# Optimization experiments

Measured on AMD Instinct MI355X. Metric: run time of the kernel, lower is better.

The kernel has to match this reference:

```python
"""Hybrid bidirectional encoder block: parallel short gated convolution (LFM2/Hymba style)
and Conformer convolution module branches, Griffin-style per-channel sigmoid merge, one output
projection, adaLN conditioning, pre-RMSNorm, plain residual, final RMSNorm.

Inputs:  x (BATCH, SEQ, D_MODEL) float32, c (BATCH, D_MODEL) float32, plus parameters.
Output:  (BATCH, SEQ, D_MODEL).
"""
import jax, jax.numpy as jnp
from jax import lax
import numpy as np

D_MODEL = 1024
BATCH = 8
SEQ = 4096
DEPTH = 1

W_A = 1024
W_B = 1024
K_A = 3
K_B = 31
EPS = 1e-6
SPLIT_SIZES = (W_A, W_A, W_A, W_A, W_B, W_B, W_B, D_MODEL, D_MODEL)
D_IN = sum(SPLIT_SIZES)


def rms_norm(x, gain):
    xf = x.astype(jnp.float32)
    y = xf * lax.rsqrt(jnp.mean(xf * xf, axis=-1, keepdims=True) + EPS)
    return (y * gain.astype(jnp.float32)).astype(x.dtype)


def layer_norm(x, gain, bias):
    xf = x.astype(jnp.float32)
    mu = jnp.mean(xf, axis=-1, keepdims=True)
    var = jnp.mean(jnp.square(xf - mu), axis=-1, keepdims=True)
    y = (xf - mu) * lax.rsqrt(var + EPS)
    return (y * gain.astype(jnp.float32) + bias.astype(jnp.float32)).astype(x.dtype)


def depthwise_conv_centred(u, w):
    """u: (B, S, C), w: (K, C) with K odd; zero-padded centred depthwise convolution over S."""
    k, ch = w.shape
    pad = (k - 1) // 2
    return lax.conv_general_dilated(
        u, w[:, None, :].astype(u.dtype), window_strides=(1,), padding=[(pad, pad)],
        dimension_numbers=("NWC", "WIO", "NWC"), feature_group_count=ch)


def split_columns(p):
    idx = np.cumsum(np.array(SPLIT_SIZES))[:-1].tolist()
    return jnp.split(p, idx, axis=-1)


def setup_inputs(seed: int = 0) -> dict:
    key = jax.random.key(seed)
    ks = jax.random.split(key, 20)
    f32 = jnp.float32

    def nrm(k, shape, scale):
        return jax.random.normal(k, shape, f32) * scale

    L, D = DEPTH, D_MODEL
    return {
        "x": nrm(ks[0], (BATCH, SEQ, D), 1.0),
        "c": nrm(ks[1], (BATCH, D), 1.0),
        "norm_gain": 1.0 + nrm(ks[2], (L, D), 0.02),
        "w_ada": nrm(ks[3], (L, D, 3 * D), 0.5 * D ** -0.5),
        "b_ada": nrm(ks[4], (L, 3 * D), 0.02),
        "w_in": nrm(ks[5], (L, D, D_IN), D ** -0.5),
        "b_merge": nrm(ks[6], (L, 2 * D), 0.02),
        "conv_a_w": nrm(ks[7], (L, K_A, W_A), K_A ** -0.5),
        "w_out_a": nrm(ks[8], (L, W_A, D), W_A ** -0.5),
        "conv_b_w": nrm(ks[9], (L, K_B, W_B), K_B ** -0.5),
        "conv_b_bias": nrm(ks[10], (L, W_B), 0.02),
        "ln_b_gain": 1.0 + nrm(ks[11], (L, W_B), 0.02),
        "ln_b_bias": nrm(ks[12], (L, W_B), 0.02),
        "w_out_b": nrm(ks[13], (L, W_B, D), W_B ** -0.5),
        "b_out_b": nrm(ks[14], (L, D), 0.02),
        "w_o": nrm(ks[15], (L, D, D), D ** -0.5),
        "final_gain": 1.0 + nrm(ks[16], (D,), 0.02),
    }


def reference(x, c, norm_gain, w_ada, b_ada, w_in, b_merge, conv_a_w, w_out_a,
              conv_b_w, conv_b_bias, ln_b_gain, ln_b_bias, w_out_b, b_out_b, w_o,
              final_gain):
    c_act = jax.nn.silu(c)
    for l in range(DEPTH):
        mod = c_act @ w_ada[l] + b_ada[l]
        shift, scale, gate = jnp.split(mod, 3, axis=-1)
        h = rms_norm(x, norm_gain[l]) * (1.0 + scale[:, None, :]) + shift[:, None, :]

        proj = h @ w_in[l]
        b_a, c_a, v_a, z_a, a_b, g_b, z_b, m_a, m_b = split_columns(proj)
        bm_a, bm_b = jnp.split(b_merge[l], 2, axis=-1)

        y_a = b_a * depthwise_conv_centred(c_a * v_a, conv_a_w[l])
        y_a = (y_a * jax.nn.silu(z_a)) @ w_out_a[l]

        u_b = a_b * jax.nn.sigmoid(g_b)
        u_b = depthwise_conv_centred(u_b, conv_b_w[l]) + conv_b_bias[l]
        u_b = jax.nn.silu(layer_norm(u_b, ln_b_gain[l], ln_b_bias[l]))
        y_b = (u_b * jax.nn.silu(z_b)) @ w_out_b[l] + b_out_b[l]

        merged = jax.nn.sigmoid(m_a + bm_a) * y_a + jax.nn.sigmoid(m_b + bm_b) * y_b
        x = x + gate[:, None, :] * (merged @ w_o[l])
    return rms_norm(x, final_gain)
```

## Files before the change

### kernel.hip

```cpp
#include <hip/hip_runtime.h>
#include <hip/hip_cooperative_groups.h>
#include <cstdio>
namespace cg = cooperative_groups;

#ifndef N_LAUNCHES
#define N_LAUNCHES 1
#endif

#define LAS __attribute__((address_space(3)))
typedef unsigned short bf16_t;
typedef short bf16x8 __attribute__((ext_vector_type(8)));
typedef float f32x4 __attribute__((ext_vector_type(4)));
typedef unsigned u32x4 __attribute__((ext_vector_type(4)));
typedef unsigned u32x2 __attribute__((ext_vector_type(2)));

constexpr int D = 1024, NBATCH = 8, SEQ = 4096, M = NBATCH * SEQ, DIN = 9216;
constexpr float EPS = 1e-6f;
constexpr int LDS_BYTES = 131072;

constexpr size_t WS_W1T = 0;
constexpr size_t WS_WAB = WS_W1T + (size_t)DIN * D * 2;
constexpr size_t WS_WOT = WS_WAB + (size_t)2 * D * D * 2;
constexpr size_t WS_MOD = WS_WOT + (size_t)D * D * 2;
constexpr size_t WS_ACT = WS_MOD + 131072;
constexpr size_t SLOT = (size_t)M * D * 2;
constexpr size_t WS_END = WS_ACT + 7 * SLOT;

__device__ __forceinline__ float bflo(unsigned u) { return __uint_as_float(u << 16); }
__device__ __forceinline__ float bfhi(unsigned u) { return __uint_as_float(u & 0xffff0000u); }
__device__ __forceinline__ unsigned cvt_pk_bf16(float lo, float hi) { unsigned r; asm("v_cvt_pk_bf16_f32 %0, %1, %2" : "=v"(r) : "v"(lo), "v"(hi)); return r; }
__device__ __forceinline__ float sigm(float x) { return __builtin_amdgcn_rcpf(1.0f + __builtin_amdgcn_exp2f(-1.44269504f * x)); }
__device__ __forceinline__ float silu(float x) { return x * sigm(x); }
__device__ __forceinline__ void unpack8(const u32x4 v, float (&f)[8]) {
    f[0] = bflo(v.x); f[1] = bfhi(v.x); f[2] = bflo(v.y); f[3] = bfhi(v.y); f[4] = bflo(v.z); f[5] = bfhi(v.z); f[6] = bflo(v.w); f[7] = bfhi(v.w);
}
__device__ __forceinline__ u32x4 pack8(const float (&f)[8]) {
    u32x4 o; o.x = cvt_pk_bf16(f[0], f[1]); o.y = cvt_pk_bf16(f[2], f[3]); o.z = cvt_pk_bf16(f[4], f[5]); o.w = cvt_pk_bf16(f[6], f[7]); return o;
}
__device__ __forceinline__ float wave_sum(float v) {
#pragma unroll
    for (int o = 1; o < 64; o <<= 1) v += __shfl_xor(v, o);
    return v;
}
__device__ __forceinline__ float half_sum(float v) {
#pragma unroll
    for (int o = 1; o < 32; o <<= 1) v += __shfl_xor(v, o);
    return v;
}

namespace pg8 {
constexpr int BM = 256, BK = 64, HALF = 128, HTB = HALF * BK * 2, STAGE_BYTES = 8 * HTB, NXCD = 8, WGM = 8;
__host__ __device__ __forceinline__ int lds_byte(int r, int c) { const int st = (r >> 4) * 2 + (c >> 5), rr = r & 15, cc = c & 31, ob = rr * 64 + cc * 2; return st * 1024 + (ob ^ (((ob >> 9) & 1) << 5)); }
__host__ __device__ __forceinline__ void stage_rc(int b, int& R, int& C) { const int st = b / 1024, sb = b % 1024, swz = sb ^ (((sb >> 9) & 1) << 5); R = (st >> 1) * 16 + swz / 64; C = (st & 1) * 32 + (swz % 64) / 2; }
__host__ __device__ __forceinline__ int perm32(int rho) { const int n = rho >> 4, i = rho & 15; return 8 * (i >> 2) + 4 * n + (i & 3); }

struct Unit { int pm, pn; };
struct Gemm { const bf16_t* A; const bf16_t* Bt; int M, N, K; };

struct StaticOrder {
    int nM, nN, nwg, G, c;
    __device__ void init(int M_, int N_, int G_, int c_) { nM = M_ / BM; nN = N_ / BM; nwg = nM * nN; G = G_; c = c_; }
    __device__ bool map(long L, Unit& u) const {
        if (L >= nwg) return false;
        int wgid = (int)L; { const int q = nwg / NXCD, r = nwg % NXCD, xcd = wgid % NXCD, off = wgid / NXCD; wgid = (xcd < r ? xcd * (q + 1) : r * (q + 1) + (xcd - r) * q) + off; }
        const int nig = WGM * nN, gid = wgid / nig, fm = gid * WGM, gsz = (nM - fm) < WGM ? (nM - fm) : WGM;
        u.pm = fm + ((wgid % nig) % gsz); u.pn = (wgid % nig) / gsz; return true;
    }
    __device__ bool next(int i, Unit& u) const { return map((long)i * G + c, u); }
    __device__ __forceinline__ void a_ready(const Unit&) const {}
    __device__ __forceinline__ void done(const Unit&) const {}
};
struct PairOrder : StaticOrder {
    __device__ bool next(int i, Unit& u) const {
        const int j = i >> 1, h = i & 1;
        if (!map((long)j * G + c, u)) return false;
        u.pm += h * nM; u.pn += h * nN; return true;
    }
};

template <class Epi, class Sched>
__device__ __forceinline__ void gemm_phase(LAS unsigned char* lds, const Gemm g, const Sched& S, const Epi& E) {
    const int tid = threadIdx.x, wid = __builtin_amdgcn_readfirstlane(tid >> 6), lane = tid & 63, wr = wid >> 2, wc = wid & 3, fr = lane & 15, fq = lane >> 4;
    const int K = g.K, nt = K / BK;
    unsigned voffA[2], voffB[2];
#pragma unroll
    for (int i = 0; i < 2; ++i) { int R, C; stage_rc(tid * 16 + i * 8192, R, C); const int Rb = Epi::PERM ? ((R & ~31) + perm32(R & 31)) : R;
        voffA[i] = (unsigned)(R * K + C) * 2u; voffB[i] = (unsigned)(Rb * K + C) * 2u; }
    const size_t kstep = (size_t)(BK * 2);
    const size_t hstep = (size_t)HALF * K * 2;
    const size_t tstep = 2 * hstep;
    const unsigned ldsw = (unsigned)wid * 1024u;
    const int aoff = lds_byte(wr * 64 + fr, fq * 8), boff = lds_byte(wc * 32 + fr, fq * 8);
#define PG8_SA(b, h) (((b) * 2 + (h)) * HTB)
#define PG8_SB(b, h) ((4 + (b) * 2 + (h)) * HTB)
#define PG8_STAGE(bufoff, gbase, voff) do { _Pragma("unroll") for (int _i = 0; _i < 2; ++_i) \
        __builtin_amdgcn_global_load_lds((const unsigned*)((const char*)(gbase) + (voff)[_i]), (LAS unsigned*)(lds + (bufoff) + ldsw + _i * 8192), 16, 0, 0); } while (0)
#define PG8_LDA(dst, b, h) do { _Pragma("unroll") for (int m = 0; m < 4; ++m) _Pragma("unroll") for (int k = 0; k < 2; ++k) dst[m][k] = *(const LAS bf16x8*)(lds + PG8_SA(b, h) + aoff + m * 2048 + k * 1024); } while (0)
#define PG8_LDB(dst, b, h) do { _Pragma("unroll") for (int n = 0; n < 2; ++n) _Pragma("unroll") for (int k = 0; k < 2; ++k) dst[n][k] = *(const LAS bf16x8*)(lds + PG8_SB(b, h) + boff + n * 2048 + k * 1024); } while (0)
#define PG8_MMA(ai, bj, At, Bt) do { __builtin_amdgcn_s_setprio(1); _Pragma("unroll") for (int m = 0; m < 4; ++m) _Pragma("unroll") for (int n = 0; n < 2; ++n) _Pragma("unroll") for (int k = 0; k < 2; ++k) \
        acc[ai][bj][m][n] = __builtin_amdgcn_mfma_f32_16x16x32_bf16(Bt[n][k], At[m][k], acc[ai][bj][m][n], 0, 0, 0); __builtin_amdgcn_s_setprio(0); } while (0)
#define PG8_WAIT_V(n) asm volatile("s_waitcnt vmcnt(" #n ")" ::: "memory")
#define PG8_WAIT_L(n) asm volatile("s_waitcnt lgkmcnt(" #n ")" ::: "memory")
#define PG8_BAR __builtin_amdgcn_s_barrier()
#define PG8_SCHED __builtin_amdgcn_sched_barrier(0)
    Unit cur, nxt; int ui = 0;
    if (!S.next(0, cur)) return;
    f32x4 acc[2][2][4][2];
#pragma unroll
    for (int a = 0; a < 2; ++a)
#pragma unroll
        for (int b = 0; b < 2; ++b)
#pragma unroll
            for (int m = 0; m < 4; ++m)
#pragma unroll
                for (int n = 0; n < 2; ++n) acc[a][b][m][n] = (f32x4){0.f, 0.f, 0.f, 0.f};
    bf16x8 At[4][2], B0[2][2], B1[2][2];
    const char* cA = (const char*)g.A + (size_t)cur.pm * tstep; const char* cB = (const char*)g.Bt + (size_t)cur.pn * tstep;
    S.a_ready(cur);
    PG8_STAGE(PG8_SB(0, 0), cB, voffB); PG8_STAGE(PG8_SA(0, 0), cA, voffA); PG8_STAGE(PG8_SB(0, 1), cB + hstep, voffB); PG8_STAGE(PG8_SA(0, 1), cA + hstep, voffA);
    if (wr == 1) PG8_BAR;
    PG8_WAIT_V(4); PG8_BAR;
    PG8_STAGE(PG8_SB(1, 0), cB + kstep, voffB); PG8_STAGE(PG8_SA(1, 0), cA + kstep, voffA); PG8_STAGE(PG8_SB(1, 1), cB + hstep + kstep, voffB);
    PG8_WAIT_V(6); PG8_BAR;
    for (;;) {
        const bool has_next = S.next(ui + 1, nxt);
        const char* nA = has_next ? (const char*)g.A + (size_t)nxt.pm * tstep : cA; const char* nB = has_next ? (const char*)g.Bt + (size_t)nxt.pn * tstep : cB;
        for (int t = 0; t < nt; t += 2) {
            const bool last = (t == nt - 2);
            const char* a1 = cA + (size_t)(t + 1) * kstep;
            const char* a2 = last ? nA : cA + (size_t)(t + 2) * kstep; const char* b2 = last ? nB : cB + (size_t)(t + 2) * kstep;
            const char* a3 = a2 + kstep; const char* b3 = b2 + kstep;
            if (last && has_next) S.a_ready(nxt);
            PG8_LDB(B0, 0, 0); PG8_SCHED; PG8_LDA(At, 0, 0); PG8_STAGE(PG8_SA(1, 1), a1 + hstep, voffA);
            PG8_WAIT_L(8); PG8_BAR; PG8_WAIT_L(0); PG8_MMA(0, 0, At, B0); PG8_BAR; PG8_SCHED;
            PG8_LDB(B1, 0, 1); PG8_STAGE(PG8_SB(0, 0), b2, voffB);
            PG8_BAR; PG8_WAIT_L(0); PG8_MMA(0, 1, At, B1); PG8_BAR;
            PG8_LDA(At, 0, 1); PG8_STAGE(PG8_SA(0, 0), a2, voffA);
            PG8_BAR; PG8_WAIT_L(0); PG8_MMA(1, 0, At, B0); PG8_BAR; PG8_SCHED;
            PG8_STAGE(PG8_SB(0, 1), b2 + hstep, voffB);
            PG8_WAIT_V(6); PG8_BAR; PG8_MMA(1, 1, At, B1); PG8_BAR;
            PG8_LDB(B0, 1, 0); PG8_SCHED; PG8_LDA(At, 1, 0); PG8_STAGE(PG8_SA(0, 1), a2 + hstep, voffA);
            PG8_WAIT_L(8); PG8_BAR; PG8_WAIT_L(0); PG8_MMA(0, 0, At, B0); PG8_BAR; PG8_SCHED;
            PG8_LDB(B1, 1, 1); PG8_STAGE(PG8_SB(1, 0), b3, voffB);
            PG8_BAR; PG8_WAIT_L(0); PG8_MMA(0, 1, At, B1); PG8_BAR;
            PG8_LDA(At, 1, 1); PG8_STAGE(PG8_SA(1, 0), a3, voffA);
            PG8_BAR; PG8_WAIT_L(0); PG8_MMA(1, 0, At, B0); PG8_BAR; PG8_SCHED;
            PG8_STAGE(PG8_SB(1, 1), b3 + hstep, voffB);
            PG8_WAIT_V(6); PG8_BAR; PG8_MMA(1, 1, At, B1); PG8_BAR;
        }
        E(acc, cur, wr, wc, fr, fq); S.done(cur);
        if (!has_next) break;
#pragma unroll
        for (int a = 0; a < 2; ++a)
#pragma unroll
            for (int b = 0; b < 2; ++b)
#pragma unroll
                for (int m = 0; m < 4; ++m)
#pragma unroll
                    for (int n = 0; n < 2; ++n) acc[a][b][m][n] = (f32x4){0.f, 0.f, 0.f, 0.f};
        cur = nxt; cA = nA; cB = nB; ++ui;
    }
    PG8_WAIT_V(0);
    if (wr == 0) PG8_BAR;
    PG8_BAR;
#undef PG8_SA
#undef PG8_SB
#undef PG8_STAGE
#undef PG8_LDA
#undef PG8_LDB
#undef PG8_MMA
#undef PG8_WAIT_V
#undef PG8_WAIT_L
#undef PG8_BAR
#undef PG8_SCHED
}
}


struct Epi1 {
    static constexpr bool PERM = true;
    bf16_t* act;
    template <int MODE> __device__ __forceinline__ void pair(const f32x4 (&acc)[2][2][4][2], bf16_t* O, int row0, int col0) const {
#pragma unroll
        for (int ai = 0; ai < 2; ++ai)
#pragma unroll
            for (int m = 0; m < 4; ++m) {
                float r[8];
#pragma unroll
                for (int n = 0; n < 2; ++n)
#pragma unroll
                    for (int j = 0; j < 4; ++j) { const float a = acc[ai][0][m][n][j], b = acc[ai][1][m][n][j];
                        r[4 * n + j] = MODE == 0 ? a * b : (MODE == 1 ? a * silu(b) : a * sigm(b)); }
                *(u32x4*)(O + (size_t)(row0 + ai * 128 + m * 16) * D + col0) = pack8(r);
            }
    }
    template <int MODE> __device__ __forceinline__ void single(const f32x4 (&acc)[2][2][4][2], bf16_t* O, int row0, int col0) const {
#pragma unroll
        for (int bj = 0; bj < 2; ++bj)
#pragma unroll
            for (int ai = 0; ai < 2; ++ai)
#pragma unroll
                for (int m = 0; m < 4; ++m) {
                    float r[8];
#pragma unroll
                    for (int j = 0; j < 4; ++j) { const float v0 = acc[ai][bj][m][0][j], v1 = acc[ai][bj][m][1][j];
                        r[j] = MODE == 0 ? silu(v0) : v0; r[4 + j] = MODE == 0 ? silu(v1) : v1; }
                    *(u32x4*)(O + (size_t)(row0 + ai * 128 + m * 16) * D + col0 + bj * 128) = pack8(r);
                }
    }
    __device__ __forceinline__ void operator()(const f32x4 (&acc)[2][2][4][2], const pg8::Unit& u, int wr, int wc, int fr, int fq) const {
        const int row0 = u.pm * 256 + wr * 64 + fr, tile = u.pn;
        if (tile < 24) {
            const int grp = tile >> 3, col0 = 128 * (tile & 7) + wc * 32 + 8 * fq;
            if (grp == 0) pair<0>(acc, act + 1 * (SLOT / 2), row0, col0);
            else if (grp == 1) pair<1>(acc, act + 2 * (SLOT / 2), row0, col0);
            else pair<2>(acc, act + 4 * (SLOT / 2), row0, col0);
        } else {
            const int t2 = tile - 24, g2 = t2 >> 2, col0 = 256 * (t2 & 3) + wc * 32 + 8 * fq;
            if (g2 == 0) single<0>(acc, act + 3 * (SLOT / 2), row0, col0);
            else single<1>(acc, act + (4 + g2) * (SLOT / 2), row0, col0);
        }
    }
};

struct EpiY {
    static constexpr bool PERM = true;
    bf16_t* Y;
    __device__ __forceinline__ void operator()(const f32x4 (&acc)[2][2][4][2], const pg8::Unit& u, int wr, int wc, int fr, int fq) const {
        const int row0 = u.pm * 256 + wr * 64 + fr, col0 = (u.pn & 3) * 256 + wc * 32 + 8 * fq;
#pragma unroll
        for (int bj = 0; bj < 2; ++bj)
#pragma unroll
            for (int ai = 0; ai < 2; ++ai)
#pragma unroll
                for (int m = 0; m < 4; ++m) {
                    float r[8];
#pragma unroll
                    for (int j = 0; j < 4; ++j) { r[j] = acc[ai][bj][m][0][j]; r[4 + j] = acc[ai][bj][m][1][j]; }
                    *(u32x4*)(Y + (size_t)(row0 + ai * 128 + m * 16) * D + col0 + bj * 128) = pack8(r);
                }
    }
};
struct EpiF {
    static constexpr bool PERM = false;
    float* out;
    __device__ __forceinline__ void operator()(const f32x4 (&acc)[2][2][4][2], const pg8::Unit& u, int wr, int wc, int fr, int fq) const {
        const int row0 = u.pm * 256 + wr * 64 + fr, col0 = u.pn * 256 + wc * 32 + 4 * fq;
#pragma unroll
        for (int ai = 0; ai < 2; ++ai)
#pragma unroll
            for (int m = 0; m < 4; ++m) { float* rowp = out + (size_t)(row0 + ai * 128 + m * 16) * D + col0;
#pragma unroll
                for (int bj = 0; bj < 2; ++bj)
#pragma unroll
                    for (int n = 0; n < 2; ++n) *(f32x4*)(rowp + bj * 128 + n * 16) = acc[ai][bj][m][n]; }
    }
};

__device__ __forceinline__ int w1_srccol(int nc) {
    const int tile = nc >> 8, within = nc & 255;
    if (tile < 24) { const int grp = tile >> 3, half = within >> 7, ch = 128 * (tile & 7) + (within & 127);
        const int split = grp == 0 ? (half ? 2 : 1) : (grp == 1 ? (half ? 3 : 0) : (half ? 5 : 4));
        return split * 1024 + ch; }
    const int t2 = tile - 24;
    return (6 + (t2 >> 2)) * 1024 + 256 * (t2 & 3) + within;
}
__device__ __forceinline__ void transpose_item(const float* W, int ldw, int srccol0, bf16_t* WT, int row0, int k0, LAS float* scr, int lane) {
#pragma unroll 8
    for (int i = 0; i < 32; ++i) { const int kk = 2 * i + (lane >> 5); scr[kk * 33 + (lane & 31)] = W[(size_t)(k0 + kk) * ldw + srccol0 + (lane & 31)]; }
    asm volatile("s_waitcnt lgkmcnt(0)" ::: "memory");
    const int c = lane & 7;
#pragma unroll
    for (int j = 0; j < 4; ++j) { const int n = (lane >> 3) + 8 * j; const LAS float* s = scr + (8 * c) * 33 + n;
        u32x4 o; o.x = cvt_pk_bf16(s[0 * 33], s[1 * 33]); o.y = cvt_pk_bf16(s[2 * 33], s[3 * 33]); o.z = cvt_pk_bf16(s[4 * 33], s[5 * 33]); o.w = cvt_pk_bf16(s[6 * 33], s[7 * 33]);
        *(u32x4*)(WT + (size_t)(row0 + n) * D + k0 + 8 * c) = o; }
    asm volatile("s_waitcnt lgkmcnt(0)" ::: "memory");
}
__device__ __forceinline__ void p0_phase(LAS unsigned char* lds, const float* c, const float* w_ada, const float* b_ada, const float* w_in, const float* w_out_a, const float* w_out_b,
                                         const float* w_o, unsigned char* ws, int G) {
    const int tid = threadIdx.x, lane = tid & 63, wave = tid >> 6;
    float* mod = (float*)(ws + WS_MOD);
    for (int item = blockIdx.x; item < 192; item += G) {
        LAS float* cact = (LAS float*)lds;
        LAS float* red = (LAS float*)(lds + 32768);
        for (int i = tid; i < NBATCH * D; i += 512) cact[i] = silu(c[i]);
        __syncthreads();
        const int col = tid & 15, kg = tid >> 4, j = item * 16 + col;
        float a[8];
#pragma unroll
        for (int b = 0; b < 8; ++b) a[b] = 0.f;
#pragma unroll 8
        for (int kk = 0; kk < 32; ++kk) { const int k = kg * 32 + kk; const float w = w_ada[(size_t)k * (3 * D) + j];
#pragma unroll
            for (int b = 0; b < 8; ++b) a[b] = fmaf(cact[b * D + k], w, a[b]); }
#pragma unroll
        for (int b = 0; b < 8; ++b) red[(b * 16 + col) * 33 + kg] = a[b];
        __syncthreads();
        if (tid < 128) { const int b = tid >> 4, cl = tid & 15; float s = 0.f;
            for (int q = 0; q < 32; ++q) s += red[(b * 16 + cl) * 33 + q];
            mod[b * 3 * D + item * 16 + cl] = s + b_ada[item * 16 + cl]; }
        __syncthreads();
    }
    LAS float* scr = (LAS float*)(lds + wave * 8448);
    const int gw = blockIdx.x * 8 + wave, NGW = G * 8;
    bf16_t* W1T = (bf16_t*)(ws + WS_W1T); bf16_t* WAB = (bf16_t*)(ws + WS_WAB); bf16_t* WOT = (bf16_t*)(ws + WS_WOT);
    constexpr int I1 = 16 * (DIN / 32), I2 = 16 * (D / 32);
    for (int it = gw; it < I1 + 3 * I2; it += NGW) {
        int r = it;
        if (r < I1) { const int kb = r / (DIN / 32), nb = r % (DIN / 32); transpose_item(w_in, DIN, w1_srccol(nb * 32), W1T, nb * 32, kb * 64, scr, lane); continue; }
        r -= I1;
        const int which = r / I2; r -= which * I2;
        const int kb = r / (D / 32), nb = r % (D / 32);
        if (which == 0) transpose_item(w_out_a, D, nb * 32, WAB, nb * 32, kb * 64, scr, lane);
        else if (which == 1) transpose_item(w_out_b, D, nb * 32, WAB, D + nb * 32, kb * 64, scr, lane);
        else transpose_item(w_o, D, nb * 32, WOT, nb * 32, kb * 64, scr, lane);
    }
}

__device__ __forceinline__ void p1_phase(const float* x, const float* gain, const float* mod, bf16_t* H, int G) {
    const int lane = threadIdx.x & 63, gw = blockIdx.x * 8 + (threadIdx.x >> 6), NGW = G * 8;
    for (int row = gw; row < M; row += NGW) {
        const f32x4* xr = (const f32x4*)(x + (size_t)row * D) + lane;
        f32x4 v[4]; float ss = 0.f;
#pragma unroll
        for (int j = 0; j < 4; ++j) { v[j] = xr[64 * j]; ss += (v[j].x * v[j].x + v[j].y * v[j].y) + (v[j].z * v[j].z + v[j].w * v[j].w); }
        const float r = rsqrtf(wave_sum(ss) * (1.f / D) + EPS);
        const float* shift = mod + (size_t)(row >> 12) * 3 * D; const float* scale = shift + D;
#pragma unroll
        for (int j = 0; j < 4; ++j) { const int cidx = 4 * lane + 256 * j;
            const f32x4 g = *(const f32x4*)(gain + cidx), sc = *(const f32x4*)(scale + cidx), sh = *(const f32x4*)(shift + cidx);
            const f32x4 h = (v[j] * r) * g * (1.0f + sc) + sh;
            u32x2 o; o.x = cvt_pk_bf16(h.x, h.y); o.y = cvt_pk_bf16(h.z, h.w);
            *(u32x2*)(H + (size_t)row * D + cidx) = o; }
    }
}

__device__ __forceinline__ void p3a_phase(const bf16_t* CV, bf16_t* BZ, const float* wa, int G) {
    const int gt = blockIdx.x * 512 + threadIdx.x, NT = G * 512;
    for (int item = gt; item < (M / 4) * (D / 8); item += NT) {
        const int tq = item >> 7, cb = (item & 127) * 8, t0 = tq * 4, p0 = t0 & (SEQ - 1);
        float w0[8], w1[8], w2[8];
        { const f32x4 a = *(const f32x4*)(wa + cb), b = *(const f32x4*)(wa + cb + 4), c2 = *(const f32x4*)(wa + D + cb), d = *(const f32x4*)(wa + D + cb + 4),
              e2 = *(const f32x4*)(wa + 2 * D + cb), f = *(const f32x4*)(wa + 2 * D + cb + 4);
#pragma unroll
          for (int e = 0; e < 4; ++e) { w0[e] = a[e]; w0[4 + e] = b[e]; w1[e] = c2[e]; w1[4 + e] = d[e]; w2[e] = e2[e]; w2[4 + e] = f[e]; } }
        u32x4 rows[6], bzr[4];
#pragma unroll
        for (int i = 0; i < 6; ++i) { const int pos = p0 - 1 + i; rows[i] = (u32x4){0u, 0u, 0u, 0u};
            if (pos >= 0 && pos < SEQ) rows[i] = *(const u32x4*)(CV + (size_t)(t0 - 1 + i) * D + cb); }
#pragma unroll
        for (int j = 0; j < 4; ++j) bzr[j] = *(const u32x4*)(BZ + (size_t)(t0 + j) * D + cb);
#pragma unroll
        for (int j = 0; j < 4; ++j) { float a[8], b[8], c[8], bz[8], r[8];
            unpack8(rows[j], a); unpack8(rows[j + 1], b); unpack8(rows[j + 2], c); unpack8(bzr[j], bz);
#pragma unroll
            for (int e = 0; e < 8; ++e) r[e] = bz[e] * (w0[e] * a[e] + w1[e] * b[e] + w2[e] * c[e]);
            *(u32x4*)(BZ + (size_t)(t0 + j) * D + cb) = pack8(r); }
    }
}
__device__ __forceinline__ void p3b_phase(LAS unsigned char* lds, bf16_t* SZ, const bf16_t* U, const float* wb, const float* cbias, const float* lng, const float* lnb, int G) {
    const int tid = threadIdx.x, co = tid & 31, tg = tid >> 5;
    LAS unsigned char* ut = lds;
    LAS unsigned char* wt = lds + 49152;
    for (int tile = blockIdx.x; tile < M / 64; tile += G) {
        const int t0 = tile * 64, p0 = t0 & (SEQ - 1);
        u32x4 pk[4][4];
        float s1[4], s2[4];
#pragma unroll
        for (int j = 0; j < 4; ++j) { s1[j] = 0.f; s2[j] = 0.f; }
#pragma unroll
        for (int ch = 0; ch < 4; ++ch) {
            __syncthreads();
            int c0 = ch * 256; asm volatile("" : "+s"(c0) :: "memory");
            const int cb = c0 + co * 8;
            {   const bf16_t* ug = U + (size_t)(t0 - 15 + tg) * D + c0 + co * 8; LAS unsigned char* ul = ut + tg * 512 + co * 16;
#pragma unroll
                for (int it = 0; it < 6; ++it) { const int r = it * 16 + tg, pos = p0 - 15 + r;
                    if (it < 5 || tg < 14) { u32x4 v = (u32x4){0u, 0u, 0u, 0u};
                        if (pos >= 0 && pos < SEQ) v = *(const u32x4*)(ug + (size_t)it * 16 * D);
                        *(LAS u32x4*)(ul + it * 8192) = v; } }
                const int wv = tid >> 6, cc = tid & 63;
                const float* wg = wb + (size_t)wv * D + c0 + cc * 4; LAS unsigned char* wl = wt + ((wv * 2 + (cc & 1)) * 32 + (cc >> 1)) * 16;
#pragma unroll
                for (int it = 0; it < 4; ++it) { if (it < 3 || wv < 7) *(LAS f32x4*)(wl + it * 8192) = *(const f32x4*)(wg + (size_t)it * 8 * D); } }
            __syncthreads();
            float acc[4][8];
            {   const f32x4 b0 = *(const f32x4*)(cbias + cb), b1 = *(const f32x4*)(cbias + cb + 4);
#pragma unroll
                for (int j = 0; j < 4; ++j)
#pragma unroll
                    for (int e = 0; e < 4; ++e) { acc[j][e] = b0[e]; acc[j][4 + e] = b1[e]; } }
            const LAS unsigned char* ub = ut + (tg * 4) * 512 + co * 16;
            const LAS unsigned char* wp = wt + co * 16;
#pragma unroll 1
            for (int k = 0; k < 30; k += 2) {
                float ur[5][8];
#pragma unroll
                for (int i = 0; i < 5; ++i) unpack8(*(const LAS u32x4*)(ub + (k + i) * 512), ur[i]);
                const f32x4 wa0 = *(const LAS f32x4*)(wp + k * 1024), wa1 = *(const LAS f32x4*)(wp + k * 1024 + 512);
                const f32x4 wb0 = *(const LAS f32x4*)(wp + k * 1024 + 1024), wb1 = *(const LAS f32x4*)(wp + k * 1024 + 1536);
#pragma unroll
                for (int j = 0; j < 4; ++j)
#pragma unroll
                    for (int e = 0; e < 4; ++e) {
                        acc[j][e] = fmaf(wb0[e], ur[j + 1][e], fmaf(wa0[e], ur[j][e], acc[j][e]));
                        acc[j][4 + e] = fmaf(wb1[e], ur[j + 1][4 + e], fmaf(wa1[e], ur[j][4 + e], acc[j][4 + e])); }
            }
            {   float ur[4][8];
#pragma unroll
                for (int i = 0; i < 4; ++i) unpack8(*(const LAS u32x4*)(ub + (30 + i) * 512), ur[i]);
                const f32x4 wa0 = *(const LAS f32x4*)(wp + 30 * 1024), wa1 = *(const LAS f32x4*)(wp + 30 * 1024 + 512);
#pragma unroll
                for (int j = 0; j < 4; ++j)
#pragma unroll
                    for (int e = 0; e < 4; ++e) { acc[j][e] = fmaf(wa0[e], ur[j][e], acc[j][e]); acc[j][4 + e] = fmaf(wa1[e], ur[j][4 + e], acc[j][4 + e]); }
            }
#pragma unroll
            for (int j = 0; j < 4; ++j) {
#pragma unroll
                for (int e = 0; e < 8; ++e) { s1[j] += acc[j][e]; s2[j] = fmaf(acc[j][e], acc[j][e], s2[j]); }
                pk[ch][j] = pack8(acc[j]); }
        }
        float mean[4], rstd[4];
#pragma unroll
        for (int j = 0; j < 4; ++j) { mean[j] = half_sum(s1[j]) * (1.f / D); const float ex2 = half_sum(s2[j]) * (1.f / D);
            rstd[j] = rsqrtf(fmaxf(ex2 - mean[j] * mean[j], 0.f) + EPS); }
#pragma unroll
        for (int ch = 0; ch < 4; ++ch) { int c0 = ch * 256; asm volatile("" : "+s"(c0) :: "memory"); const int cb = c0 + co * 8;
            float g[8], b[8];
            { const f32x4 g0 = *(const f32x4*)(lng + cb), g1 = *(const f32x4*)(lng + cb + 4), b0 = *(const f32x4*)(lnb + cb), b1 = *(const f32x4*)(lnb + cb + 4);
#pragma unroll
              for (int e = 0; e < 4; ++e) { g[e] = g0[e]; g[4 + e] = g1[e]; b[e] = b0[e]; b[4 + e] = b1[e]; } }
#pragma unroll
            for (int j = 0; j < 4; ++j) { const size_t off = (size_t)(t0 + tg * 4 + j) * D + cb;
                float sz[8], v[8], r[8]; unpack8(*(const u32x4*)(SZ + off), sz); unpack8(pk[ch][j], v);
#pragma unroll
                for (int e = 0; e < 8; ++e) { const float y = (v[e] - mean[j]) * rstd[j] * g[e] + b[e]; r[e] = silu(y) * sz[e]; }
                *(u32x4*)(SZ + off) = pack8(r); } }
    }
}

__device__ __forceinline__ void merge_phase(const bf16_t* MA, const bf16_t* MB, const bf16_t* YA, const bf16_t* YB, bf16_t* MG, const float* bmerge, const float* bob, int G) {
    const int gt = blockIdx.x * 512 + threadIdx.x, NT = G * 512;
    const int cb = (gt & 127) * 8;
    float ba[8], bb[8], bo[8];
    { const f32x4 a0 = *(const f32x4*)(bmerge + cb), a1 = *(const f32x4*)(bmerge + cb + 4), b0 = *(const f32x4*)(bmerge + D + cb), b1 = *(const f32x4*)(bmerge + D + cb + 4),
          c0 = *(const f32x4*)(bob + cb), c1 = *(const f32x4*)(bob + cb + 4);
#pragma unroll
      for (int e = 0; e < 4; ++e) { ba[e] = a0[e]; ba[4 + e] = a1[e]; bb[e] = b0[e]; bb[4 + e] = b1[e]; bo[e] = c0[e]; bo[4 + e] = c1[e]; } }
    for (size_t i = gt; i < (size_t)M * D / 8; i += NT) {
        float ma[8], mb[8], ya[8], yb[8], r[8];
        unpack8(*(const u32x4*)(MA + i * 8), ma); unpack8(*(const u32x4*)(MB + i * 8), mb); unpack8(*(const u32x4*)(YA + i * 8), ya); unpack8(*(const u32x4*)(YB + i * 8), yb);
#pragma unroll
        for (int e = 0; e < 8; ++e) r[e] = sigm(ma[e] + ba[e]) * ya[e] + sigm(mb[e] + bb[e]) * (yb[e] + bo[e]);
        *(u32x4*)(MG + i * 8) = pack8(r);
    }
}

__device__ __forceinline__ void p7_phase(float* out, const float* x, const float* mod, const float* fgain, int G) {
    const int lane = threadIdx.x & 63, gw = blockIdx.x * 8 + (threadIdx.x >> 6), NGW = G * 8;
    f32x4 g[4];
#pragma unroll
    for (int j = 0; j < 4; ++j) g[j] = *(const f32x4*)(fgain + 4 * lane + 256 * j);
    for (int row = gw; row < M; row += NGW) {
        f32x4* yr = (f32x4*)(out + (size_t)row * D) + lane; const f32x4* xr = (const f32x4*)(x + (size_t)row * D) + lane;
        const f32x4* gt = (const f32x4*)(mod + (size_t)(row >> 12) * 3 * D + 2 * D) + lane;
        f32x4 v[4]; float ss = 0.f;
#pragma unroll
        for (int j = 0; j < 4; ++j) { v[j] = xr[64 * j] + gt[64 * j] * yr[64 * j]; ss += (v[j].x * v[j].x + v[j].y * v[j].y) + (v[j].z * v[j].z + v[j].w * v[j].w); }
        const float r = rsqrtf(wave_sum(ss) * (1.f / D) + EPS);
#pragma unroll
        for (int j = 0; j < 4; ++j) yr[64 * j] = (v[j] * r) * g[j];
    }
}

struct Args { const float* in[17]; float* out; unsigned char* ws; int ph_lo, ph_hi; };

__global__ void __launch_bounds__(512, 2) fwd_kernel(Args a) {
    extern __shared__ __attribute__((aligned(16))) unsigned char shm[];
    LAS unsigned char* lds = (LAS unsigned char*)shm;
    cg::grid_group grid = cg::this_grid();
    const int G = gridDim.x, lo = a.ph_lo, hi = a.ph_hi;
    unsigned char* ws = a.ws;
    bf16_t* act = (bf16_t*)(ws + WS_ACT);
    const float* mod = (const float*)(ws + WS_MOD);
#define IN(k) (lo <= (k) && (k) < hi)
#define SEAM(k) do { if (IN(k) && IN((k) + 1)) grid.sync(); } while (0)
    if (IN(0)) p0_phase(lds, a.in[1], a.in[3], a.in[4], a.in[5], a.in[8], a.in[13], a.in[15], ws, G);
    SEAM(0);
    if (IN(1)) p1_phase(a.in[0], a.in[2], mod, act, G);
    SEAM(1);
    if (IN(2)) { pg8::Gemm g{act, (const bf16_t*)(ws + WS_W1T), M, DIN, D}; pg8::StaticOrder S; S.init(M, DIN, G, (int)blockIdx.x);
        Epi1 E{act}; pg8::gemm_phase<Epi1, pg8::StaticOrder>(lds, g, S, E); }
    SEAM(2);
    if (IN(3)) { p3a_phase(act + 1 * (SLOT / 2), act + 2 * (SLOT / 2), a.in[7], G);
        p3b_phase(lds, act + 3 * (SLOT / 2), act + 4 * (SLOT / 2), a.in[9], a.in[10], a.in[11], a.in[12], G); }
    SEAM(3);
    if (IN(4)) { pg8::Gemm g{act + 2 * (SLOT / 2), (const bf16_t*)(ws + WS_WAB), M, D, D}; pg8::PairOrder S; S.init(M, D, G, (int)blockIdx.x);
        EpiY E{act}; pg8::gemm_phase<EpiY, pg8::PairOrder>(lds, g, S, E); }
    SEAM(4);
    if (IN(5)) merge_phase(act + 5 * (SLOT / 2), act + 6 * (SLOT / 2), act, act + 1 * (SLOT / 2), act + 4 * (SLOT / 2), a.in[6], a.in[14], G);
    SEAM(5);
    if (IN(6)) { pg8::Gemm g{act + 4 * (SLOT / 2), (const bf16_t*)(ws + WS_WOT), M, D, D}; pg8::StaticOrder S; S.init(M, D, G, (int)blockIdx.x);
        EpiF E{a.out}; pg8::gemm_phase<EpiF, pg8::StaticOrder>(lds, g, S, E); }
    SEAM(6);
    if (IN(7)) p7_phase(a.out, a.in[0], mod, a.in[16], G);
#undef IN
#undef SEAM
}

extern "C" void kernel_launch(void* const* d_in, const int* in_sizes, int n_in, void* d_out, int out_size, void* d_ws, size_t ws_size, hipStream_t stream) {
    static int grid = 0;
    if (grid == 0) {
        if (n_in != 17 || out_size != M * D || ws_size < WS_END) { fprintf(stderr, "kernel_launch: unexpected shapes (n_in %d out %d ws %zu, need %zu)\n", n_in, out_size, ws_size, (size_t)WS_END); grid = -1; return; }
        int dev = 0, cus = 0, per_cu = 0;
        (void)hipGetDevice(&dev); (void)hipDeviceGetAttribute(&cus, hipDeviceAttributeMultiprocessorCount, dev);
        if (hipFuncSetAttribute((const void*)fwd_kernel, hipFuncAttributeMaxDynamicSharedMemorySize, LDS_BYTES) != hipSuccess) { fprintf(stderr, "kernel_launch: hipFuncSetAttribute failed\n"); grid = -1; return; }
        if (hipOccupancyMaxActiveBlocksPerMultiprocessor(&per_cu, (const void*)fwd_kernel, 512, LDS_BYTES) != hipSuccess || per_cu < 1) { fprintf(stderr, "kernel_launch: occupancy query says %d\n", per_cu); per_cu = 1; }
        (void)hipGetLastError();
        grid = cus;
    }
    if (grid < 0) return;
    Args a{};
    for (int i = 0; i < 17; ++i) a.in[i] = (const float*)d_in[i];
    a.out = (float*)d_out; a.ws = (unsigned char*)d_ws;
#if N_LAUNCHES == 1
    a.ph_lo = 0; a.ph_hi = 8;
    void* args[] = {&a};
    hipError_t e = hipLaunchCooperativeKernel((const void*)fwd_kernel, dim3(grid), dim3(512), args, LDS_BYTES, stream);
    if (e != hipSuccess) fprintf(stderr, "cooperative launch failed: %s (grid %d)\n", hipGetErrorString(e), grid);
#else
    for (int ph = 0; ph < 8; ++ph) { a.ph_lo = ph; a.ph_hi = ph + 1; hipLaunchKernelGGL(fwd_kernel, dim3(grid), dim3(512), LDS_BYTES, stream, a); }
#endif
}
```

Before: 1.216 ms.

## Replace cooperative grid.sync with hierarchical per-XCD atomic barrier

Swaps the cooperative-groups grid.sync used at most phase seams for a custom two-level barrier. Blocks first arrive on a per-XCD counter, and the last block from each XCD then arrives on a top-level counter, which reduces contention on a single cache line across chiplets. The barrier state is zeroed with a memset before each launch, and spin loops carry a timeout escape. It adds risk around correctness of memory ordering, and the extra memset launch adds host-side overhead.

```diff
diff --git a/kernel.hip b/kernel.hip
--- a/kernel.hip
+++ b/kernel.hip
@@ -16,12 +16,13 @@
 
 constexpr int D = 1024, NBATCH = 8, SEQ = 4096, M = NBATCH * SEQ, DIN = 9216;
 constexpr float EPS = 1e-6f;
-constexpr int LDS_BYTES = 131072;
+constexpr int LDS_BYTES = 131072 + 16;
 
 constexpr size_t WS_W1T = 0;
 constexpr size_t WS_WAB = WS_W1T + (size_t)DIN * D * 2;
 constexpr size_t WS_WOT = WS_WAB + (size_t)2 * D * D * 2;
 constexpr size_t WS_MOD = WS_WOT + (size_t)D * D * 2;
+constexpr size_t WS_BAR = WS_MOD + 98304;
 constexpr size_t WS_ACT = WS_MOD + 131072;
 constexpr size_t SLOT = (size_t)M * D * 2;
 constexpr size_t WS_END = WS_ACT + 7 * SLOT;
@@ -474,6 +475,68 @@
     }
 }
 
+
+#define XB_TMO      128
+#define XB_XCNT(j)  (256  + 64 * (j))
+#define XB_XSUB(j)  (1280 + 64 * (j))
+#define XB_XGEN(j)  (2304 + 64 * (j))
+#define XB_TOP      3328
+#define XB_TOPGEN   3392
+#define XCD_BAR_WORDS 3456
+#define XB_SPIN_CAP (1u << 18)
+__device__ __forceinline__ unsigned xb_ld(unsigned* p)              { return __hip_atomic_load(p, __ATOMIC_RELAXED, __HIP_MEMORY_SCOPE_AGENT); }
+__device__ __forceinline__ unsigned xb_add(unsigned* p, unsigned v) { return __hip_atomic_fetch_add(p, v, __ATOMIC_RELAXED, __HIP_MEMORY_SCOPE_AGENT); }
+__device__ __forceinline__ unsigned xb_xcc_id() { return (unsigned)__builtin_amdgcn_s_getreg((3 << 11) | 20) & 0xFu; }
+#define XB_SPIN(cond, bar) do { unsigned _sp = 0; while (cond) { __builtin_amdgcn_s_sleep(1); \
+    if ((++_sp & 255u) == 0u) { if (xb_ld(&(bar)[XB_TMO])) break; if (_sp > XB_SPIN_CAP) { atomicAdd(&(bar)[XB_TMO], 1u); break; } } } } while (0)
+struct XcdBarrier { unsigned* bar; unsigned x; volatile LAS unsigned* st; };
+__device__ __forceinline__ XcdBarrier xcd_barrier_post(unsigned* bar, volatile LAS unsigned* st) {
+    XcdBarrier b; b.bar = bar; b.x = xb_xcc_id(); b.st = st;
+    if (threadIdx.x == 0) (void)xb_add(&bar[XB_XCNT(b.x)], 1u);
+    return b;
+}
+__device__ __forceinline__ void xcd_barrier_complete(unsigned* bar, unsigned x, unsigned& nloc, unsigned& nx) {
+    const unsigned G = gridDim.x * gridDim.y * gridDim.z;
+    unsigned sum, cnt, mine, sp = 0u;
+    for (;;) {
+        sum = 0u; cnt = 0u; mine = 0u;
+#pragma unroll
+        for (unsigned j = 0; j < 16; ++j) { const unsigned c = xb_ld(&bar[XB_XCNT(j)]); sum += c; cnt += (c > 0u) ? 1u : 0u; mine = (j == x) ? c : mine; }
+        if (sum == G) break;
+        __builtin_amdgcn_s_sleep(1);
+        if ((++sp & 255u) == 0u) { if (xb_ld(&bar[XB_TMO])) break; if (sp > XB_SPIN_CAP) { atomicAdd(&bar[XB_TMO], 1u); break; } }
+    }
+    nloc = mine > 0u ? mine : 1u; nx = cnt > 0u ? cnt : 1u;
+}
+__device__ __forceinline__ void xcd_barrier(const XcdBarrier& b) {
+    asm volatile("s_waitcnt vmcnt(0)" ::: "memory");
+    __syncthreads();
+    if (threadIdx.x == 0) {
+        unsigned* bar = b.bar;
+        __builtin_amdgcn_s_waitcnt(0);
+        unsigned nloc = b.st[0], nx = b.st[1];
+        if (nloc == 0u) { xcd_barrier_complete(bar, b.x, nloc, nx); b.st[0] = nloc; b.st[1] = nx; }
+        const unsigned old = xb_add(&bar[XB_XSUB(b.x)], 1u);
+        const unsigned gen = old / nloc;
+        if (old + 1u == (gen + 1u) * nloc) {
+            __builtin_amdgcn_fence(__ATOMIC_RELEASE, "agent");
+            asm volatile("s_waitcnt vmcnt(0)" ::: "memory");
+            const unsigned og = xb_add(&bar[XB_TOP], 1u);
+            const unsigned tg = og / nx;
+            if (og + 1u == (tg + 1u) * nx) xb_add(&bar[XB_TOPGEN], 1u);
+            else XB_SPIN(xb_ld(&bar[XB_TOPGEN]) == tg, bar);
+            __builtin_amdgcn_fence(__ATOMIC_ACQUIRE, "agent");
+            xb_add(&bar[XB_XGEN(b.x)], 1u);
+            asm volatile("s_waitcnt vmcnt(0)" ::: "memory");
+        } else {
+            XB_SPIN(xb_ld(&bar[XB_XGEN(b.x)]) == gen, bar);
+            __builtin_amdgcn_fence(__ATOMIC_ACQUIRE, "agent");
+            asm volatile("s_waitcnt vmcnt(0)" ::: "memory");
+        }
+    }
+    __syncthreads();
+}
+
 struct Args { const float* in[17]; float* out; unsigned char* ws; int ph_lo, ph_hi; };
 
 __global__ void __launch_bounds__(512, 2) fwd_kernel(Args a) {
@@ -485,7 +548,12 @@
     bf16_t* act = (bf16_t*)(ws + WS_ACT);
     const float* mod = (const float*)(ws + WS_MOD);
 #define IN(k) (lo <= (k) && (k) < hi)
-#define SEAM(k) do { if (IN(k) && IN((k) + 1)) grid.sync(); } while (0)
+#define SEAM(k) do { if (IN(k) && IN((k) + 1)) { if ((k) == 0) grid.sync(); else xcd_barrier(xbar); } } while (0)
+    volatile LAS unsigned* xst = (volatile LAS unsigned*)(lds + 131072);
+    if (threadIdx.x < 4) xst[threadIdx.x] = 0u;
+    __syncthreads();
+    XcdBarrier xbar; xbar.bar = (unsigned*)(ws + WS_BAR); xbar.x = 0; xbar.st = xst;
+    if (hi - lo > 1) xbar = xcd_barrier_post((unsigned*)(ws + WS_BAR), xst);
     if (IN(0)) p0_phase(lds, a.in[1], a.in[3], a.in[4], a.in[5], a.in[8], a.in[13], a.in[15], ws, G);
     SEAM(0);
     if (IN(1)) p1_phase(a.in[0], a.in[2], mod, act, G);
@@ -525,6 +593,7 @@
     for (int i = 0; i < 17; ++i) a.in[i] = (const float*)d_in[i];
     a.out = (float*)d_out; a.ws = (unsigned char*)d_ws;
 #if N_LAUNCHES == 1
+    (void)hipMemsetAsync((char*)d_ws + WS_BAR, 0, XCD_BAR_WORDS * 4, stream);
     a.ph_lo = 0; a.ph_hi = 8;
     void* args[] = {&a};
     hipError_t e = hipLaunchCooperativeKernel((const void*)fwd_kernel, dim3(grid), dim3(512), args, LDS_BYTES, stream);
```

Result: faster. 1.095 ms (-10.0%).
